# Performance work log

Hardware: AMD Instinct MI355X
Metric: run time of the kernel (lower is better)

## Reference

```python
"""Interleaved hybrid decoder trunk: 2 layers, short gated conv mixer / chunked causal spatial-gating mixer, each followed by a causal ConvFFN.

Inputs:
  x          (BATCH, SEQ, D_MODEL) float32 residual stream
  parameters stacked per mixer type (A: short-conv layers, B: spatial-gating layers) and per layer for the FFN.
Output:
  (BATCH, SEQ, D_MODEL) float32, after the final RMSNorm.
"""
import jax, jax.numpy as jnp
from jax import lax

D_MODEL = 2048
BATCH = 2
SEQ = 8192
DEPTH = 2

N_MIXERS = 2
CONV_WIDTH = 3
CHUNK = 128
SG_GROUPS = 8
SG_WIDTH = D_MODEL
D_FF = 5632
RMS_EPS = 1e-5
N_A = (DEPTH + 1) // 2
N_B = DEPTH // 2


def rmsnorm(x, g):
    xf = x.astype(jnp.float32)
    inv = lax.rsqrt(jnp.mean(xf * xf, axis=-1, keepdims=True) + RMS_EPS)
    return (xf * inv).astype(x.dtype) * g


def causal_dwconv3(x, w):
    """Depthwise causal conv over positions. x: (B,S,C), w: (3,C); y[t] = w0 x[t-2] + w1 x[t-1] + w2 x[t]."""
    s = x.shape[1]
    xp = jnp.pad(x, ((0, 0), (CONV_WIDTH - 1, 0), (0, 0)))
    return xp[:, :s] * w[0] + xp[:, 1:s + 1] * w[1] + xp[:, 2:s + 2] * w[2]


def short_conv_mixer(h, w_in, w_conv, w_out):
    """y = W_out( B * conv3( C * xs ) ), [B, C, xs] = W_in h."""
    bcx = jnp.einsum('bsd,de->bse', h, w_in)
    gb, gc, xs = jnp.split(bcx, 3, axis=-1)
    y = gb * causal_dwconv3(gc * xs, w_conv)
    return jnp.einsum('bsd,de->bse', y, w_out)


def spatial_gating_mixer(h, w_in, v_norm, w_s, b_s, w_out):
    """gMLP spatial gating inside 128-position chunks, causal (lower-triangular W_s per head group)."""
    bsz, s, _ = h.shape
    z = jax.nn.gelu(jnp.einsum('bsd,de->bse', h, w_in))
    u, v = jnp.split(z, 2, axis=-1)
    v = rmsnorm(v, v_norm)
    n_chunks = s // CHUNK
    vr = v.reshape(bsz, n_chunks, CHUNK, SG_GROUPS, SG_WIDTH // SG_GROUPS)
    mask = jnp.tril(jnp.ones((CHUNK, CHUNK), dtype=w_s.dtype))
    ws = w_s * mask
    mixed = jnp.einsum('hts,bnshc->bnthc', ws, vr) + b_s.T[None, None, :, :, None]
    gate = mixed.reshape(bsz, s, SG_WIDTH)
    return jnp.einsum('bsd,de->bse', u * gate, w_out)


def conv_ffn(h, w_up, conv_w, conv_b, w_down):
    """Gated MLP with a causal depthwise conv between up-projection and activation."""
    up = jnp.einsum('bsd,df->bsf', h, w_up)
    up = causal_dwconv3(up, conv_w) + conv_b
    g, a = jnp.split(up, 2, axis=-1)
    return jnp.einsum('bsf,fd->bsd', jax.nn.silu(g) * a, w_down)


def setup_inputs(seed: int = 0) -> dict:
    key = jax.random.key(seed)
    ks = jax.random.split(key, 20)
    f32 = jnp.float32
    D = D_MODEL
    def nrm(k, shape, scale):
        return jax.random.normal(k, shape, f32) * scale
    def gain(k, shape):
        return 1.0 + 0.02 * jax.random.normal(k, shape, f32)
    return {
        "x": nrm(ks[0], (BATCH, SEQ, D), 1.0),
        "a_norm": gain(ks[1], (N_A, D)),
        "a_in": nrm(ks[2], (N_A, D, 3 * D), D ** -0.5),
        "a_conv": nrm(ks[3], (N_A, CONV_WIDTH, D), CONV_WIDTH ** -0.5),
        "a_out": nrm(ks[4], (N_A, D, D), D ** -0.5),
        "b_norm": gain(ks[5], (N_B, D)),
        "b_in": nrm(ks[6], (N_B, D, 2 * SG_WIDTH), D ** -0.5),
        "b_vnorm": gain(ks[7], (N_B, SG_WIDTH)),
        "b_ws": nrm(ks[8], (N_B, SG_GROUPS, CHUNK, CHUNK), CHUNK ** -0.5),
        "b_bs": gain(ks[9], (N_B, SG_GROUPS, CHUNK)),
        "b_out": nrm(ks[10], (N_B, SG_WIDTH, D), SG_WIDTH ** -0.5),
        "f_norm": gain(ks[11], (DEPTH, D)),
        "f_up": nrm(ks[12], (DEPTH, D, 2 * D_FF), D ** -0.5),
        "f_conv_w": nrm(ks[13], (DEPTH, CONV_WIDTH, 2 * D_FF), CONV_WIDTH ** -0.5),
        "f_conv_b": nrm(ks[14], (DEPTH, 2 * D_FF), 0.01),
        "f_down": nrm(ks[15], (DEPTH, D_FF, D), D_FF ** -0.5),
        "final_norm": gain(ks[16], (D,)),
    }


def reference(x, a_norm, a_in, a_conv, a_out, b_norm, b_in, b_vnorm, b_ws, b_bs, b_out,
              f_norm, f_up, f_conv_w, f_conv_b, f_down, final_norm):
    for i in range(DEPTH):
        j = i // N_MIXERS
        if i % N_MIXERS == 0:
            h = rmsnorm(x, a_norm[j])
            x = x + short_conv_mixer(h, a_in[j], a_conv[j], a_out[j])
        else:
            h = rmsnorm(x, b_norm[j])
            x = x + spatial_gating_mixer(h, b_in[j], b_vnorm[j], b_ws[j], b_bs[j], b_out[j])
        h = rmsnorm(x, f_norm[i])
        x = x + conv_ffn(h, f_up[i], f_conv_w[i], f_conv_b[i], f_down[i])
    return rmsnorm(x, final_norm)
```

## Files before the change

### kernel.hip

```cpp
#include <hip/hip_runtime.h>
#include <hip/hip_cooperative_groups.h>
#include <cstdio>
namespace cg = cooperative_groups;

#define LAS __attribute__((address_space(3)))
typedef unsigned short bf16_t;
typedef short bf16x8 __attribute__((ext_vector_type(8)));
typedef float f32x4 __attribute__((ext_vector_type(4)));
typedef unsigned u32x4 __attribute__((ext_vector_type(4)));
typedef unsigned u32x2 __attribute__((ext_vector_type(2)));

constexpr int DM = 2048, SEQ = 8192, MROWS = 16384, DFF = 5632, NUP = 11264, NAIN = 6144, NBIN = 4096;
constexpr float RMS_EPS = 1e-5f;
constexpr size_t MiB = 1u << 20;
constexpr size_t OFF_SS = 0;
constexpr size_t OFF_BAR = 512 * 1024;
constexpr size_t OFF_W_AIN = 1 * MiB;
constexpr size_t OFF_W_AOUT = OFF_W_AIN + 24 * MiB;
constexpr size_t OFF_W_UP0 = OFF_W_AOUT + 8 * MiB;
constexpr size_t OFF_W_DN0 = OFF_W_UP0 + 44 * MiB;
constexpr size_t OFF_W_BIN = OFF_W_DN0 + 22 * MiB;
constexpr size_t OFF_W_BOUT = OFF_W_BIN + 16 * MiB;
constexpr size_t OFF_W_UP1 = OFF_W_BOUT + 8 * MiB;
constexpr size_t OFF_W_DN1 = OFF_W_UP1 + 44 * MiB;
constexpr size_t OFF_XB = OFF_W_DN1 + 22 * MiB;
constexpr size_t OFF_BIG = OFF_XB + 64 * MiB;
constexpr size_t OFF_SIDE = OFF_BIG + 192 * MiB;
constexpr size_t WS_NEED = OFF_SIDE + 22 * MiB;

constexpr int LDS_BYTES = 132096;

__device__ __forceinline__ unsigned cvt_pk_bf16(float lo, float hi) { unsigned r; asm volatile("v_cvt_pk_bf16_f32 %0, %1, %2" : "=v"(r) : "v"(lo), "v"(hi)); return r; }
__device__ __forceinline__ float bf_lo(unsigned w) { return __uint_as_float(w << 16); }
__device__ __forceinline__ float bf_hi(unsigned w) { return __uint_as_float(w & 0xffff0000u); }
__device__ __forceinline__ float wave_sum(float v) {
#pragma unroll
    for (int o = 1; o < 64; o <<= 1) v += __shfl_xor(v, o);
    return v;
}
__device__ __forceinline__ float fast_rcp(float x) { return __builtin_amdgcn_rcpf(x); }
__device__ __forceinline__ float gelu_tanh(float x) {
    const float u = 0.7978845608028654f * (x + 0.044715f * x * x * x);
    return x * fast_rcp(1.0f + __builtin_amdgcn_exp2f(-2.8853900817779268f * u));
}
__device__ __forceinline__ float silu(float x) { return x * fast_rcp(1.0f + __builtin_amdgcn_exp2f(-1.4426950408889634f * x)); }
__device__ __forceinline__ float inv_rms(float ss) { return __builtin_amdgcn_rsqf(ss * (1.0f / DM) + RMS_EPS); }


#define XB_TMO      128
#define XB_XCNT(j)  (256  + 64 * (j))
#define XB_XSUB(j)  (1280 + 64 * (j))
#define XB_XGEN(j)  (2304 + 64 * (j))
#define XB_TOP      3328
#define XB_TOPGEN   3392
#define XCD_BAR_WORDS 3456
#define XB_SPIN_CAP (1u << 22)
__device__ __forceinline__ unsigned xb_ld(unsigned* p)              { return __hip_atomic_load(p, __ATOMIC_RELAXED, __HIP_MEMORY_SCOPE_AGENT); }
__device__ __forceinline__ unsigned xb_add(unsigned* p, unsigned v) { return __hip_atomic_fetch_add(p, v, __ATOMIC_RELAXED, __HIP_MEMORY_SCOPE_AGENT); }
__device__ __forceinline__ unsigned xb_xcc_id() { return (unsigned)__builtin_amdgcn_s_getreg((3 << 11) | 20) & 0xFu; }
#define XB_SPIN(cond, bar) do { unsigned _sp = 0; while (cond) { __builtin_amdgcn_s_sleep(1); \
    if ((++_sp & 255u) == 0u) { if (xb_ld(&(bar)[XB_TMO])) break; if (_sp > XB_SPIN_CAP) { atomicAdd(&(bar)[XB_TMO], 1u); break; } } } } while (0)
struct XcdBarrier { unsigned* bar; unsigned x; volatile LAS unsigned* st; };
__device__ __forceinline__ XcdBarrier xcd_barrier_post(unsigned* bar, volatile LAS unsigned* st) {
    XcdBarrier b; b.bar = bar; b.x = xb_xcc_id(); b.st = st;
    if (threadIdx.x == 0) (void)xb_add(&bar[XB_XCNT(b.x)], 1u);
    return b;
}
__device__ __forceinline__ void xcd_barrier_complete(unsigned* bar, unsigned x, unsigned& nloc, unsigned& nx) {
    const unsigned G = gridDim.x * gridDim.y * gridDim.z;
    unsigned sum, cnt, mine, sp = 0u;
    for (;;) {
        sum = 0u; cnt = 0u; mine = 0u;
#pragma unroll
        for (unsigned j = 0; j < 16; ++j) { const unsigned c = xb_ld(&bar[XB_XCNT(j)]); sum += c; cnt += (c > 0u) ? 1u : 0u; mine = (j == x) ? c : mine; }
        if (sum == G) break;
        __builtin_amdgcn_s_sleep(1);
        if ((++sp & 255u) == 0u) { if (xb_ld(&bar[XB_TMO])) break; if (sp > XB_SPIN_CAP) { atomicAdd(&bar[XB_TMO], 1u); break; } }
    }
    nloc = mine > 0u ? mine : 1u; nx = cnt > 0u ? cnt : 1u;
}
__device__ __forceinline__ void xcd_barrier(const XcdBarrier& b) {
    asm volatile("s_waitcnt vmcnt(0)" ::: "memory");
    __syncthreads();
    if (threadIdx.x == 0) {
        unsigned* bar = b.bar;
        __builtin_amdgcn_s_waitcnt(0);
        unsigned nloc = b.st[0], nx = b.st[1];
        if (nloc == 0u) { xcd_barrier_complete(bar, b.x, nloc, nx); b.st[0] = nloc; b.st[1] = nx; }
        const unsigned old = xb_add(&bar[XB_XSUB(b.x)], 1u);
        const unsigned gen = old / nloc;
        if (old + 1u == (gen + 1u) * nloc) {
            __builtin_amdgcn_fence(__ATOMIC_RELEASE, "agent");
            asm volatile("s_waitcnt vmcnt(0)" ::: "memory");
            const unsigned og = xb_add(&bar[XB_TOP], 1u);
            const unsigned tg = og / nx;
            if (og + 1u == (tg + 1u) * nx) xb_add(&bar[XB_TOPGEN], 1u);
            else XB_SPIN(xb_ld(&bar[XB_TOPGEN]) == tg, bar);
            __builtin_amdgcn_fence(__ATOMIC_ACQUIRE, "agent");
            xb_add(&bar[XB_XGEN(b.x)], 1u);
            asm volatile("s_waitcnt vmcnt(0)" ::: "memory");
        } else {
            XB_SPIN(xb_ld(&bar[XB_XGEN(b.x)]) == gen, bar);
            __builtin_amdgcn_fence(__ATOMIC_ACQUIRE, "agent");
            asm volatile("s_waitcnt vmcnt(0)" ::: "memory");
        }
    }
    __syncthreads();
}

constexpr int BM = 256, BK = 64, HALF = 128, HTB = HALF * BK * 2, NXCD = 8, WGM = 4;
__device__ __forceinline__ int lds_byte(int r, int c) { const int st = (r >> 4) * 2 + (c >> 5), rr = r & 15, cc = c & 31, ob = rr * 64 + cc * 2; return st * 1024 + (ob ^ (((ob >> 9) & 1) << 5)); }
__device__ __forceinline__ void stage_rc(int b, int& R, int& C) { const int st = b / 1024, sb = b % 1024, swz = sb ^ (((sb >> 9) & 1) << 5); R = (st >> 1) * 16 + swz / 64; C = (st & 1) * 32 + (swz % 64) / 2; }
__device__ __forceinline__ int perm32(int rho) { const int n = rho >> 4, i = rho & 15; return 8 * (i >> 2) + 4 * n + (i & 3); }

struct Unit { int pm, pn; };
struct StaticOrder {
    int nM, nN, nwg, G, c;
    __device__ void init(int M, int N, int G_, int c_) { nM = M / BM; nN = N / BM; nwg = nM * nN; G = G_; c = c_; }
    __device__ bool next(int i, Unit& u) const {
        const long L = (long)i * G + c; if (L >= nwg) return false;
        int wgid = (int)L; { const int q = nwg / NXCD, r = nwg % NXCD, xcd = wgid % NXCD, off = wgid / NXCD; wgid = (xcd < r ? xcd * (q + 1) : r * (q + 1) + (xcd - r) * q) + off; }
        const int nig = WGM * nN, gid = wgid / nig, fm = gid * WGM, gsz = (nM - fm) < WGM ? (nM - fm) : WGM;
        u.pm = fm + ((wgid % nig) % gsz); u.pn = (wgid % nig) / gsz; return true;
    }
};

template <int MODE> struct Epi {
    bf16_t* O; int ldo; const float* ss_in; float* ss_out; const float* base; float* outf; bf16_t* xb; bf16_t* halo;
    __device__ __forceinline__ void operator()(const f32x4 (&acc)[2][2][4][2], const Unit& u, int wr, int wc, int fr, int fq) const {
        const int row0 = u.pm * BM + wr * 64 + fr, col0 = u.pn * BM + wc * 32 + 8 * fq;
#pragma unroll
        for (int ai = 0; ai < 2; ++ai)
#pragma unroll
            for (int m = 0; m < 4; ++m) {
                const int row = row0 + ai * HALF + m * 16;
                if (MODE != 3) {
                    const float inv = inv_rms(ss_in[row]);
                    float sq = 0.f;
#pragma unroll
                    for (int bj = 0; bj < 2; ++bj) {
                        f32x4 v0 = acc[ai][bj][m][0] * inv, v1 = acc[ai][bj][m][1] * inv;
                        if (MODE == 2) {
#pragma unroll
                            for (int j = 0; j < 4; ++j) { v0[j] = gelu_tanh(v0[j]); v1[j] = gelu_tanh(v1[j]); sq += v0[j] * v0[j] + v1[j] * v1[j]; }
                        }
                        u32x4 w; w.x = cvt_pk_bf16(v0[0], v0[1]); w.y = cvt_pk_bf16(v0[2], v0[3]); w.z = cvt_pk_bf16(v1[0], v1[1]); w.w = cvt_pk_bf16(v1[2], v1[3]);
                        *(u32x4*)(O + (size_t)row * ldo + col0 + bj * HALF) = w;
                    }
                    if (MODE == 2) {
                        if (u.pn >= 8) { sq += __shfl_xor(sq, 16); sq += __shfl_xor(sq, 32); if (fq == 0) atomicAdd(ss_out + row, sq); }
                    }
                } else {
                    float sq = 0.f;
#pragma unroll
                    for (int bj = 0; bj < 2; ++bj) {
                        const size_t off = (size_t)row * DM + col0 + bj * HALF;
                        const f32x4 b0 = *(const f32x4*)(base + off), b1 = *(const f32x4*)(base + off + 4);
                        const f32x4 v0 = acc[ai][bj][m][0] + b0, v1 = acc[ai][bj][m][1] + b1;
                        *(f32x4*)(outf + off) = v0; *(f32x4*)(outf + off + 4) = v1;
                        u32x4 w; w.x = cvt_pk_bf16(v0[0], v0[1]); w.y = cvt_pk_bf16(v0[2], v0[3]); w.z = cvt_pk_bf16(v1[0], v1[1]); w.w = cvt_pk_bf16(v1[2], v1[3]);
                        *(u32x4*)(xb + off) = w;
#pragma unroll
                        for (int j = 0; j < 4; ++j) sq += v0[j] * v0[j] + v1[j] * v1[j];
                    }
                    sq += __shfl_xor(sq, 16); sq += __shfl_xor(sq, 32);
                    if (fq == 0) atomicAdd(ss_out + row, sq);
                }
            }
    }
};


__device__ __forceinline__ float dpp_ror1(float v) { return __int_as_float(__builtin_amdgcn_update_dpp(0, __float_as_int(v), 0x121, 0xf, 0xf, false)); }
__device__ __forceinline__ float dpp_ror2(float v) { return __int_as_float(__builtin_amdgcn_update_dpp(0, __float_as_int(v), 0x122, 0xf, 0xf, false)); }
struct EpiFfn {
    bf16_t* act; const float* ss_in; const float* cw; const float* cb; float* side;
    __device__ __forceinline__ void operator()(const f32x4 (&acc)[2][2][4][2], const Unit& u, int wr, int wc, int fr, int fq) const {
        const int rbase = u.pm * BM + wr * 128 + fr, jg0 = u.pn * 128 + wc * 32 + 8 * fq, chunk = u.pm * 2 + wr;
        u32x2 P0[8];
#pragma unroll
        for (int n = 0; n < 2; ++n) {
            const int jg = jg0 + 4 * n;
            const f32x4 w0g = *(const f32x4*)(cw + jg), w1g = *(const f32x4*)(cw + NUP + jg), w2g = *(const f32x4*)(cw + 2 * NUP + jg), bg = *(const f32x4*)(cb + jg);
            const f32x4 w0a = *(const f32x4*)(cw + DFF + jg), w1a = *(const f32x4*)(cw + NUP + DFF + jg), w2a = *(const f32x4*)(cw + 2 * NUP + DFF + jg), ba = *(const f32x4*)(cb + DFF + jg);
            f32x4 pg = {0.f, 0.f, 0.f, 0.f}, pa = pg;
#pragma unroll
            for (int k = 0; k < 8; ++k) {
                const int ai = k >> 2, m = k & 3;
                const float inv = inv_rms(ss_in[rbase + k * 16]);
                const f32x4 ug = acc[ai][0][m][n] * inv, ua = acc[ai][1][m][n] * inv;
                if (k == 0) { if (fr < 2) { float* sp = side + (size_t)(chunk * 4 + fr) * NUP + jg; *(f32x4*)sp = ug; *(f32x4*)(sp + DFF) = ua; } }
                if (k == 7) { if (fr >= 14) { float* sp = side + (size_t)(chunk * 4 + fr - 12) * NUP + jg; *(f32x4*)sp = ug; *(f32x4*)(sp + DFF) = ua; } }
                float o[4];
#pragma unroll
                for (int e = 0; e < 4; ++e) {
                    const float p1g = dpp_ror1(fr == 15 ? pg[e] : ug[e]), p2g = dpp_ror2(fr >= 14 ? pg[e] : ug[e]);
                    const float p1a = dpp_ror1(fr == 15 ? pa[e] : ua[e]), p2a = dpp_ror2(fr >= 14 ? pa[e] : ua[e]);
                    const float cgv = w0g[e] * p2g + w1g[e] * p1g + w2g[e] * ug[e] + bg[e];
                    const float cav = w0a[e] * p2a + w1a[e] * p1a + w2a[e] * ua[e] + ba[e];
                    o[e] = silu(cgv) * cav;
                }
                u32x2 pk; pk.x = cvt_pk_bf16(o[0], o[1]); pk.y = cvt_pk_bf16(o[2], o[3]);
                if (n == 0) P0[k] = pk;
                else if (k > 0 || fr >= 2) { u32x4 w; w.x = P0[k].x; w.y = P0[k].y; w.z = pk.x; w.w = pk.y; *(u32x4*)(act + (size_t)(rbase + k * 16) * DFF + jg0) = w; }
                pg = ug; pa = ua;
                asm volatile("" ::: "memory");
            }
        }
    }
};
__device__ __forceinline__ void phase_ffn_fix(bf16_t* act, const float* side, const float* cw, const float* cb, int gtid, int NT) {
    for (int it = gtid; it < 128 * (DFF / 4); it += NT) {
        const int c = it / (DFF / 4), j = (it - c * (DFF / 4)) * 4;
        const float* s = side + (size_t)(c * 4) * NUP + j;
        const f32x4 g0 = *(const f32x4*)s, g1 = *(const f32x4*)(s + NUP), a0 = *(const f32x4*)(s + DFF), a1 = *(const f32x4*)(s + NUP + DFF);
        f32x4 gA = {0.f, 0.f, 0.f, 0.f}, gB = gA, aA = gA, aB = gA;
        if (c & 63) { const float* sp = s - 2 * NUP; gA = *(const f32x4*)sp; gB = *(const f32x4*)(sp + NUP); aA = *(const f32x4*)(sp + DFF); aB = *(const f32x4*)(sp + NUP + DFF); }
        const f32x4 w0g = *(const f32x4*)(cw + j), w1g = *(const f32x4*)(cw + NUP + j), w2g = *(const f32x4*)(cw + 2 * NUP + j), bg = *(const f32x4*)(cb + j);
        const f32x4 w0a = *(const f32x4*)(cw + DFF + j), w1a = *(const f32x4*)(cw + NUP + DFF + j), w2a = *(const f32x4*)(cw + 2 * NUP + DFF + j), ba = *(const f32x4*)(cb + DFF + j);
        float o0[4], o1[4];
#pragma unroll
        for (int e = 0; e < 4; ++e) {
            o0[e] = silu(w0g[e] * gA[e] + w1g[e] * gB[e] + w2g[e] * g0[e] + bg[e]) * (w0a[e] * aA[e] + w1a[e] * aB[e] + w2a[e] * a0[e] + ba[e]);
            o1[e] = silu(w0g[e] * gB[e] + w1g[e] * g0[e] + w2g[e] * g1[e] + bg[e]) * (w0a[e] * aB[e] + w1a[e] * a0[e] + w2a[e] * a1[e] + ba[e]);
        }
        u32x2 p0, p1; p0.x = cvt_pk_bf16(o0[0], o0[1]); p0.y = cvt_pk_bf16(o0[2], o0[3]); p1.x = cvt_pk_bf16(o1[0], o1[1]); p1.y = cvt_pk_bf16(o1[2], o1[3]);
        *(u32x2*)(act + (size_t)(c * 128) * DFF + j) = p0; *(u32x2*)(act + (size_t)(c * 128 + 1) * DFF + j) = p1;
    }
}

template <class EpiT, bool FFN = false>
__device__ __forceinline__ void gemm_phase(LAS unsigned char* lds, const bf16_t* A, int lda, const bf16_t* Bt, int Mg, int N, int K, const EpiT& E) {
    const int tid = threadIdx.x, wid = __builtin_amdgcn_readfirstlane(tid >> 6), lane = tid & 63, wr = wid >> 2, wc = wid & 3, fr = lane & 15, fq = lane >> 4;
    const int nt = K / BK;
    StaticOrder S; S.init(Mg, N, (int)gridDim.x, (int)blockIdx.x);
    unsigned voffA[2], voffB[2];
#pragma unroll
    for (int i = 0; i < 2; ++i) { int R, C; stage_rc(tid * 16 + i * 8192, R, C); const int Rb = (R & ~31) + perm32(R & 31);
        const int Ra = FFN ? ((R >> 6) * 128 + (R & 63)) : R;
        voffA[i] = (unsigned)(Ra * lda + C) * 2u; voffB[i] = (unsigned)(Rb * K + C) * 2u; }
    const size_t kstep = (size_t)(BK * 2);
    const size_t hstepA = (size_t)(FFN ? 64 : HALF) * lda * 2, hstepB = (size_t)(FFN ? DFF : HALF) * K * 2;
    const size_t tstepA = (size_t)BM * lda * 2, tstepB = (size_t)(FFN ? HALF : BM) * K * 2;
    const unsigned ldsw = (unsigned)wid * 1024u;
    const int aoff = lds_byte(wr * 64 + fr, fq * 8), boff = lds_byte(wc * 32 + fr, fq * 8);
#define PG8_SA(b, h) (((b) * 2 + (h)) * HTB)
#define PG8_SB(b, h) ((4 + (b) * 2 + (h)) * HTB)
#define PG8_STAGE(bufoff, gbase, voff) do { _Pragma("unroll") for (int _i = 0; _i < 2; ++_i) \
        __builtin_amdgcn_global_load_lds((const unsigned*)((const char*)(gbase) + (voff)[_i]), (LAS unsigned*)(lds + (bufoff) + ldsw + _i * 8192), 16, 0, 0); } while (0)
#define PG8_LDA(dst, b, h) do { _Pragma("unroll") for (int m = 0; m < 4; ++m) _Pragma("unroll") for (int k = 0; k < 2; ++k) dst[m][k] = *(const LAS bf16x8*)(lds + PG8_SA(b, h) + aoff + m * 2048 + k * 1024); } while (0)
#define PG8_LDB(dst, b, h) do { _Pragma("unroll") for (int n = 0; n < 2; ++n) _Pragma("unroll") for (int k = 0; k < 2; ++k) dst[n][k] = *(const LAS bf16x8*)(lds + PG8_SB(b, h) + boff + n * 2048 + k * 1024); } while (0)
#define PG8_MMA(ai, bj, At, Bt_) do { __builtin_amdgcn_s_setprio(1); _Pragma("unroll") for (int m = 0; m < 4; ++m) _Pragma("unroll") for (int n = 0; n < 2; ++n) _Pragma("unroll") for (int k = 0; k < 2; ++k) \
        acc[ai][bj][m][n] = __builtin_amdgcn_mfma_f32_16x16x32_bf16(Bt_[n][k], At[m][k], acc[ai][bj][m][n], 0, 0, 0); __builtin_amdgcn_s_setprio(0); } while (0)
#define PG8_WAIT_V(n) asm volatile("s_waitcnt vmcnt(" #n ")" ::: "memory")
#define PG8_WAIT_L(n) asm volatile("s_waitcnt lgkmcnt(" #n ")" ::: "memory")
#define PG8_BAR __builtin_amdgcn_s_barrier()
#define PG8_SCHED __builtin_amdgcn_sched_barrier(0)
    Unit cur, nxt; int ui = 0;
    if (!S.next(0, cur)) return;
    f32x4 acc[2][2][4][2];
#pragma unroll
    for (int a = 0; a < 2; ++a)
#pragma unroll
        for (int b = 0; b < 2; ++b)
#pragma unroll
            for (int m = 0; m < 4; ++m)
#pragma unroll
                for (int n = 0; n < 2; ++n) acc[a][b][m][n] = (f32x4){0.f, 0.f, 0.f, 0.f};
    bf16x8 At[4][2], B0[2][2], B1[2][2];
    const char* cA = (const char*)A + (size_t)cur.pm * tstepA; const char* cB = (const char*)Bt + (size_t)cur.pn * tstepB;
    PG8_STAGE(PG8_SB(0, 0), cB, voffB); PG8_STAGE(PG8_SA(0, 0), cA, voffA); PG8_STAGE(PG8_SB(0, 1), cB + hstepB, voffB); PG8_STAGE(PG8_SA(0, 1), cA + hstepA, voffA);
    if (wr == 1) PG8_BAR;
    PG8_WAIT_V(4); PG8_BAR;
    PG8_STAGE(PG8_SB(1, 0), cB + kstep, voffB); PG8_STAGE(PG8_SA(1, 0), cA + kstep, voffA); PG8_STAGE(PG8_SB(1, 1), cB + hstepB + kstep, voffB);
    PG8_WAIT_V(6); PG8_BAR;
    for (;;) {
        const bool has_next = S.next(ui + 1, nxt);
        const char* nA = has_next ? (const char*)A + (size_t)nxt.pm * tstepA : cA; const char* nB = has_next ? (const char*)Bt + (size_t)nxt.pn * tstepB : cB;
        for (int t = 0; t < nt; t += 2) {
            const bool last = (t == nt - 2);
            const char* a1 = cA + (size_t)(t + 1) * kstep;
            const char* a2 = last ? nA : cA + (size_t)(t + 2) * kstep; const char* b2 = last ? nB : cB + (size_t)(t + 2) * kstep;
            const char* a3 = a2 + kstep; const char* b3 = b2 + kstep;
            PG8_LDB(B0, 0, 0); PG8_SCHED; PG8_LDA(At, 0, 0); PG8_STAGE(PG8_SA(1, 1), a1 + hstepA, voffA);
            PG8_WAIT_L(8); PG8_BAR; PG8_WAIT_L(0); PG8_MMA(0, 0, At, B0); PG8_BAR; PG8_SCHED;
            PG8_LDB(B1, 0, 1); PG8_STAGE(PG8_SB(0, 0), b2, voffB);
            PG8_BAR; PG8_WAIT_L(0); PG8_MMA(0, 1, At, B1); PG8_BAR;
            PG8_LDA(At, 0, 1); PG8_STAGE(PG8_SA(0, 0), a2, voffA);
            PG8_BAR; PG8_WAIT_L(0); PG8_MMA(1, 0, At, B0); PG8_BAR; PG8_SCHED;
            PG8_STAGE(PG8_SB(0, 1), b2 + hstepB, voffB);
            PG8_WAIT_V(6); PG8_BAR; PG8_MMA(1, 1, At, B1); PG8_BAR;
            PG8_LDB(B0, 1, 0); PG8_SCHED; PG8_LDA(At, 1, 0); PG8_STAGE(PG8_SA(0, 1), a2 + hstepA, voffA);
            PG8_WAIT_L(8); PG8_BAR; PG8_WAIT_L(0); PG8_MMA(0, 0, At, B0); PG8_BAR; PG8_SCHED;
            PG8_LDB(B1, 1, 1); PG8_STAGE(PG8_SB(1, 0), b3, voffB);
            PG8_BAR; PG8_WAIT_L(0); PG8_MMA(0, 1, At, B1); PG8_BAR;
            PG8_LDA(At, 1, 1); PG8_STAGE(PG8_SA(1, 0), a3, voffA);
            PG8_BAR; PG8_WAIT_L(0); PG8_MMA(1, 0, At, B0); PG8_BAR; PG8_SCHED;
            PG8_STAGE(PG8_SB(1, 1), b3 + hstepB, voffB);
            PG8_WAIT_V(6); PG8_BAR; PG8_MMA(1, 1, At, B1); PG8_BAR;
        }
        E(acc, cur, wr, wc, fr, fq);
        if (!has_next) break;
#pragma unroll
        for (int a = 0; a < 2; ++a)
#pragma unroll
            for (int b = 0; b < 2; ++b)
#pragma unroll
                for (int m = 0; m < 4; ++m)
#pragma unroll
                    for (int n = 0; n < 2; ++n) acc[a][b][m][n] = (f32x4){0.f, 0.f, 0.f, 0.f};
        cur = nxt; cA = nA; cB = nB; ++ui;
    }
    PG8_WAIT_V(0);
    if (wr == 0) PG8_BAR;
    PG8_BAR;
#undef PG8_SA
#undef PG8_SB
#undef PG8_STAGE
#undef PG8_LDA
#undef PG8_LDB
#undef PG8_MMA
#undef PG8_WAIT_V
#undef PG8_WAIT_L
#undef PG8_BAR
#undef PG8_SCHED
}

__device__ __forceinline__ void p0_transpose_item(const float* W, int K, int N, bf16_t* WT, const float* gain, int item, int lane) {
    const int nblk = N / 64, kb = item / nblk, nb = item - kb * nblk, k0 = 64 * kb, n0 = 64 * nb;
    const float* src = W + (size_t)k0 * N + n0 + lane;
    float v[64];
#pragma unroll
    for (int i = 0; i < 64; ++i) v[i] = src[(size_t)i * N];
    if (gain) {
#pragma unroll
        for (int i = 0; i < 64; ++i) v[i] *= gain[k0 + i];
    }
    bf16_t* dst = WT + (size_t)(n0 + lane) * K + k0;
#pragma unroll
    for (int c = 0; c < 8; ++c) {
        u32x4 o; o.x = cvt_pk_bf16(v[8 * c], v[8 * c + 1]); o.y = cvt_pk_bf16(v[8 * c + 2], v[8 * c + 3]); o.z = cvt_pk_bf16(v[8 * c + 4], v[8 * c + 5]); o.w = cvt_pk_bf16(v[8 * c + 6], v[8 * c + 7]);
        *(u32x4*)(dst + 8 * c) = o;
    }
}

struct Params { const float* in[17]; float* out; unsigned char* ws; };

__device__ __forceinline__ void phase0(const Params& p, LAS unsigned char* lds, int gw, int NGW, int wave, int lane) {
    unsigned char* ws = p.ws;
    constexpr int I_AIN = (DM / 64) * (NAIN / 64), I_SQ = (DM / 64) * (DM / 64), I_UP = (DM / 64) * (NUP / 64), I_DN = (DFF / 64) * (DM / 64), I_BIN = (DM / 64) * (NBIN / 64);
    constexpr int NITEMS = I_AIN + 2 * I_SQ + 2 * I_UP + 2 * I_DN + I_BIN;
    for (int it = gw; it < NITEMS; it += NGW) {
        int r = it;
        if (r < I_AIN) { p0_transpose_item(p.in[2], DM, NAIN, (bf16_t*)(ws + OFF_W_AIN), p.in[1], r, lane); continue; } r -= I_AIN;
        if (r < I_SQ) { p0_transpose_item(p.in[4], DM, DM, (bf16_t*)(ws + OFF_W_AOUT), nullptr, r, lane); continue; } r -= I_SQ;
        if (r < I_UP) { p0_transpose_item(p.in[12], DM, NUP, (bf16_t*)(ws + OFF_W_UP0), p.in[11], r, lane); continue; } r -= I_UP;
        if (r < I_DN) { p0_transpose_item(p.in[15], DFF, DM, (bf16_t*)(ws + OFF_W_DN0), nullptr, r, lane); continue; } r -= I_DN;
        if (r < I_BIN) { p0_transpose_item(p.in[6], DM, NBIN, (bf16_t*)(ws + OFF_W_BIN), p.in[5], r, lane); continue; } r -= I_BIN;
        if (r < I_SQ) { p0_transpose_item(p.in[10], DM, DM, (bf16_t*)(ws + OFF_W_BOUT), nullptr, r, lane); continue; } r -= I_SQ;
        if (r < I_UP) { p0_transpose_item(p.in[12] + (size_t)DM * NUP, DM, NUP, (bf16_t*)(ws + OFF_W_UP1), p.in[11] + DM, r, lane); continue; } r -= I_UP;
        p0_transpose_item(p.in[15] + (size_t)DFF * DM, DFF, DM, (bf16_t*)(ws + OFF_W_DN1), nullptr, r, lane);
    }
    float* ss = (float*)(ws + OFF_SS);
    bf16_t* xb = (bf16_t*)(ws + OFF_XB);
    for (int m = gw; m < MROWS; m += NGW) {
        const f32x4* xr = (const f32x4*)(p.in[0] + (size_t)m * DM) + lane;
        f32x4 v[8]; float s = 0.f;
#pragma unroll
        for (int j = 0; j < 8; ++j) { v[j] = xr[64 * j]; s += (v[j][0] * v[j][0] + v[j][1] * v[j][1]) + (v[j][2] * v[j][2] + v[j][3] * v[j][3]); }
        s = wave_sum(s);
        u32x2* o = (u32x2*)(xb + (size_t)m * DM) + lane;
#pragma unroll
        for (int j = 0; j < 8; ++j) { u32x2 w; w.x = cvt_pk_bf16(v[j][0], v[j][1]); w.y = cvt_pk_bf16(v[j][2], v[j][3]); o[64 * j] = w; }
        if (lane == 0) ss[m] = s;
    }
    if (gw < 8) { unsigned* bw = (unsigned*)(ws + OFF_BAR); for (int i = gw * 64 + lane; i < 3456; i += 512) bw[i] = 0u; }
    for (int i = gw * 64 + lane; i < 5 * MROWS; i += NGW * 64) ss[MROWS + i] = 0.f;
}

__device__ __forceinline__ void phase_mixA(bf16_t* bcx, const float* cw, int gw, int NGW, int lane) {
    for (int it = gw; it < (MROWS / 32) * 4; it += NGW) {
        const int seg = it >> 2, cb = it & 3, t0 = seg * 32, j = cb * 512 + lane * 8;
        float w0[8], w1[8], w2[8], pm2[8], pm1[8];
#pragma unroll
        for (int q = 0; q < 2; ++q) { const f32x4 a = *(const f32x4*)(cw + j + 4 * q), b = *(const f32x4*)(cw + DM + j + 4 * q), c = *(const f32x4*)(cw + 2 * DM + j + 4 * q);
#pragma unroll
            for (int e = 0; e < 4; ++e) { w0[4 * q + e] = a[e]; w1[4 * q + e] = b[e]; w2[4 * q + e] = c[e]; } }
        if ((t0 & (SEQ - 1)) == 0) {
#pragma unroll
            for (int e = 0; e < 8; ++e) { pm2[e] = 0.f; pm1[e] = 0.f; }
        } else {
            const bf16_t* r2 = bcx + (size_t)(t0 - 2) * NAIN + j; const bf16_t* r1 = bcx + (size_t)(t0 - 1) * NAIN + j;
            const u32x4 c2 = *(const u32x4*)(r2 + DM), x2 = *(const u32x4*)(r2 + 2 * DM), c1 = *(const u32x4*)(r1 + DM), x1 = *(const u32x4*)(r1 + 2 * DM);
#pragma unroll
            for (int e = 0; e < 4; ++e) { pm2[2 * e] = bf_lo(c2[e]) * bf_lo(x2[e]); pm2[2 * e + 1] = bf_hi(c2[e]) * bf_hi(x2[e]); pm1[2 * e] = bf_lo(c1[e]) * bf_lo(x1[e]); pm1[2 * e + 1] = bf_hi(c1[e]) * bf_hi(x1[e]); }
        }
#pragma unroll 4
        for (int r = 0; r < 32; ++r) {
            bf16_t* rp = bcx + (size_t)(t0 + r) * NAIN + j;
            const u32x4 gb = *(const u32x4*)rp, gc = *(const u32x4*)(rp + DM), xs = *(const u32x4*)(rp + 2 * DM);
            float y[8];
#pragma unroll
            for (int e = 0; e < 4; ++e) {
                const float p0 = bf_lo(gc[e]) * bf_lo(xs[e]), p1 = bf_hi(gc[e]) * bf_hi(xs[e]);
                y[2 * e] = bf_lo(gb[e]) * (w0[2 * e] * pm2[2 * e] + w1[2 * e] * pm1[2 * e] + w2[2 * e] * p0);
                y[2 * e + 1] = bf_hi(gb[e]) * (w0[2 * e + 1] * pm2[2 * e + 1] + w1[2 * e + 1] * pm1[2 * e + 1] + w2[2 * e + 1] * p1);
                pm2[2 * e] = pm1[2 * e]; pm2[2 * e + 1] = pm1[2 * e + 1]; pm1[2 * e] = p0; pm1[2 * e + 1] = p1;
            }
            u32x4 w; w.x = cvt_pk_bf16(y[0], y[1]); w.y = cvt_pk_bf16(y[2], y[3]); w.z = cvt_pk_bf16(y[4], y[5]); w.w = cvt_pk_bf16(y[6], y[7]);
            *(u32x4*)rp = w;
        }
    }
}

__device__ __forceinline__ void phase_sg(LAS unsigned char* lds, bf16_t* z, const float* wsp, const float* bs, const float* gv, const float* ssv) {
    constexpr int LP = 136;
    LAS bf16_t* As = (LAS bf16_t*)lds;
    LAS bf16_t* Vt = (LAS bf16_t*)(lds + 128 * LP * 2);
    const int tid = threadIdx.x, wid = tid >> 6, lane = tid & 63, fr = lane & 15, fq = lane >> 4, tb = wid >> 2, cb = wid & 3;
    for (int it = blockIdx.x; it < (MROWS / 128) * 8; it += gridDim.x) {
        const int n = it >> 3, h = it & 7, r0 = n * 128, c0 = h * 256;
        {
            const int s4 = (tid & 31) * 4; float iv[4];
#pragma unroll
            for (int i = 0; i < 4; ++i) iv[i] = inv_rms(ssv[r0 + s4 + i]);
#pragma unroll
            for (int i2 = 0; i2 < 8; ++i2) { const int t = (tid >> 5) + i2 * 16; const f32x4 w = *(const f32x4*)(wsp + (size_t)(h * 128 + t) * 128 + s4);
                float a[4];
#pragma unroll
                for (int i = 0; i < 4; ++i) a[i] = (s4 + i <= t) ? w[i] * iv[i] : 0.f;
                u32x2 o; o.x = cvt_pk_bf16(a[0], a[1]); o.y = cvt_pk_bf16(a[2], a[3]);
                *(LAS u32x2*)(As + t * LP + s4) = o; }
        }
#pragma unroll
        for (int i2 = 0; i2 < 8; ++i2) {
            const int q = i2 * 512 + tid, s = q & 127, cc = q >> 7;
            const u32x4 v = *(const u32x4*)(z + (size_t)(r0 + s) * NBIN + DM + c0 + cc * 8);
#pragma unroll
            for (int i = 0; i < 4; ++i) { Vt[(cc * 8 + 2 * i) * LP + s] = (bf16_t)(v[i] & 0xffffu); Vt[(cc * 8 + 2 * i + 1) * LP + s] = (bf16_t)(v[i] >> 16); }
        }
        __syncthreads();
        f32x4 acc[4][4];
#pragma unroll
        for (int mi = 0; mi < 4; ++mi)
#pragma unroll
            for (int ni = 0; ni < 4; ++ni) acc[mi][ni] = (f32x4){0.f, 0.f, 0.f, 0.f};
#pragma unroll
        for (int ks = 0; ks < 4; ++ks) {
            bf16x8 a[4], b[4];
#pragma unroll
            for (int mi = 0; mi < 4; ++mi) a[mi] = *(const LAS bf16x8*)(As + (tb * 64 + mi * 16 + fr) * LP + ks * 32 + fq * 8);
#pragma unroll
            for (int ni = 0; ni < 4; ++ni) b[ni] = *(const LAS bf16x8*)(Vt + (cb * 64 + ni * 16 + fr) * LP + ks * 32 + fq * 8);
#pragma unroll
            for (int mi = 0; mi < 4; ++mi)
#pragma unroll
                for (int ni = 0; ni < 4; ++ni) acc[mi][ni] = __builtin_amdgcn_mfma_f32_16x16x32_bf16(b[ni], a[mi], acc[mi][ni], 0, 0, 0);
        }
#pragma unroll
        for (int mi = 0; mi < 4; ++mi) {
            const int t = tb * 64 + mi * 16 + fr; const float bias = bs[h * 128 + t];
#pragma unroll
            for (int ni = 0; ni < 4; ++ni) {
                const int c = cb * 64 + ni * 16 + 4 * fq;
                const f32x4 g = *(const f32x4*)(gv + c0 + c);
                bf16_t* up = z + (size_t)(r0 + t) * NBIN + c0 + c;
                const u32x2 uu = *(const u32x2*)up;
                const float o0 = bf_lo(uu.x) * (g[0] * acc[mi][ni][0] + bias), o1 = bf_hi(uu.x) * (g[1] * acc[mi][ni][1] + bias);
                const float o2 = bf_lo(uu.y) * (g[2] * acc[mi][ni][2] + bias), o3 = bf_hi(uu.y) * (g[3] * acc[mi][ni][3] + bias);
                u32x2 o; o.x = cvt_pk_bf16(o0, o1); o.y = cvt_pk_bf16(o2, o3);
                *(u32x2*)up = o;
            }
        }
        __syncthreads();
    }
}

__device__ __forceinline__ void phase_final(float* out, const float* ss, const float* g, int gw, int NGW, int lane) {
    for (int m = gw; m < MROWS; m += NGW) {
        const float inv = inv_rms(ss[m]);
        f32x4* xr = (f32x4*)(out + (size_t)m * DM) + lane; const f32x4* gr = (const f32x4*)g + lane;
#pragma unroll
        for (int j = 0; j < 8; ++j) { const f32x4 v = xr[64 * j]; const f32x4 gg = gr[64 * j]; xr[64 * j] = (v * inv) * gg; }
    }
}

__global__ void __launch_bounds__(512, 2) fwd_megakernel(Params p) {
    extern __shared__ __attribute__((aligned(16))) unsigned char lds_raw[];
    LAS unsigned char* lds = (LAS unsigned char*)lds_raw;
    cg::grid_group grid = cg::this_grid();
    const int tid = threadIdx.x, lane = tid & 63, wave = __builtin_amdgcn_readfirstlane(tid >> 6);
    const int gw = blockIdx.x * 8 + wave, NGW = gridDim.x * 8;
    unsigned char* ws = p.ws;
    float* ss = (float*)(ws + OFF_SS);
    float *ss0 = ss, *ss1 = ss + MROWS, *ss2 = ss + 2 * MROWS, *ssv = ss + 3 * MROWS, *ss3 = ss + 4 * MROWS, *ss4 = ss + 5 * MROWS;
    bf16_t* xb = (bf16_t*)(ws + OFF_XB);
    bf16_t* big = (bf16_t*)(ws + OFF_BIG);
    float* side = (float*)(ws + OFF_SIDE);
    float* out = p.out;

    volatile LAS unsigned* bst = (volatile LAS unsigned*)(lds + 131072);
    if (tid < 2) bst[tid] = 0u;
    phase0(p, lds, gw, NGW, wave, lane);
    grid.sync();
    const XcdBarrier xbar = xcd_barrier_post((unsigned*)(ws + OFF_BAR), bst);
#define GSYNC() xcd_barrier(xbar)
    { Epi<0> E{big, NAIN, ss0, nullptr, nullptr, nullptr, nullptr, nullptr};
      gemm_phase(lds, xb, DM, (const bf16_t*)(ws + OFF_W_AIN), MROWS, NAIN, DM, E); }
    GSYNC();
    phase_mixA(big, p.in[3], gw, NGW, lane);
    GSYNC();
    { Epi<3> E{nullptr, 0, nullptr, ss1, p.in[0], out, xb, nullptr};
      gemm_phase(lds, big, NAIN, (const bf16_t*)(ws + OFF_W_AOUT), MROWS, DM, DM, E); }
    GSYNC();
    { EpiFfn E{big, ss1, p.in[13], p.in[14], side};
      gemm_phase<EpiFfn, true>(lds, xb, DM, (const bf16_t*)(ws + OFF_W_UP0), MROWS, NUP, DM, E); }
    GSYNC();
    phase_ffn_fix(big, side, p.in[13], p.in[14], blockIdx.x * 512 + tid, gridDim.x * 512);
    GSYNC();
    { Epi<3> E{nullptr, 0, nullptr, ss2, out, out, xb, nullptr};
      gemm_phase(lds, big, DFF, (const bf16_t*)(ws + OFF_W_DN0), MROWS, DM, DFF, E); }
    GSYNC();
    { Epi<2> E{big, NBIN, ss2, ssv, nullptr, nullptr, nullptr, nullptr};
      gemm_phase(lds, xb, DM, (const bf16_t*)(ws + OFF_W_BIN), MROWS, NBIN, DM, E); }
    GSYNC();
    phase_sg(lds, big, p.in[8], p.in[9], p.in[7], ssv);
    GSYNC();
    { Epi<3> E{nullptr, 0, nullptr, ss3, out, out, xb, nullptr};
      gemm_phase(lds, big, NBIN, (const bf16_t*)(ws + OFF_W_BOUT), MROWS, DM, DM, E); }
    GSYNC();
    { EpiFfn E{big, ss3, p.in[13] + 3 * NUP, p.in[14] + NUP, side};
      gemm_phase<EpiFfn, true>(lds, xb, DM, (const bf16_t*)(ws + OFF_W_UP1), MROWS, NUP, DM, E); }
    GSYNC();
    phase_ffn_fix(big, side, p.in[13] + 3 * NUP, p.in[14] + NUP, blockIdx.x * 512 + tid, gridDim.x * 512);
    GSYNC();
    { Epi<3> E{nullptr, 0, nullptr, ss4, out, out, xb, nullptr};
      gemm_phase(lds, big, DFF, (const bf16_t*)(ws + OFF_W_DN1), MROWS, DM, DFF, E); }
    GSYNC();
    phase_final(out, ss4, p.in[16], gw, NGW, lane);
}

extern "C" void kernel_launch(void* const* d_in, const int* in_sizes, int n_in, void* d_out, int out_size, void* d_ws, size_t ws_size, hipStream_t stream) {
    static int grid_blocks = 0;
    if (grid_blocks == 0) {
        if (n_in != 17 || out_size != MROWS * DM || ws_size < WS_NEED) { fprintf(stderr, "kernel_launch: unexpected problem (n_in %d out %d ws %zu need %zu)\n", n_in, out_size, ws_size, (size_t)WS_NEED); grid_blocks = -1; return; }
        int dev = 0, cus = 0, per_cu = 0;
        hipGetDevice(&dev);
        hipDeviceGetAttribute(&cus, hipDeviceAttributeMultiprocessorCount, dev);
        if (hipFuncSetAttribute((const void*)fwd_megakernel, hipFuncAttributeMaxDynamicSharedMemorySize, LDS_BYTES) != hipSuccess) { fprintf(stderr, "kernel_launch: hipFuncSetAttribute failed\n"); grid_blocks = -1; return; }
        if (hipOccupancyMaxActiveBlocksPerMultiprocessor(&per_cu, (const void*)fwd_megakernel, 512, LDS_BYTES) != hipSuccess || per_cu < 1) { fprintf(stderr, "kernel_launch: occupancy query gave %d\n", per_cu); per_cu = 1; }
        (void)hipGetLastError();
        grid_blocks = cus * per_cu;
    }
    if (grid_blocks < 0) return;
    Params p{};
    for (int i = 0; i < 17; ++i) p.in[i] = (const float*)d_in[i];
    p.out = (float*)d_out; p.ws = (unsigned char*)d_ws;
    void* args[] = {&p};
    hipError_t e = hipLaunchCooperativeKernel((const void*)fwd_megakernel, dim3(grid_blocks), dim3(512), args, LDS_BYTES, stream);
    if (e != hipSuccess) fprintf(stderr, "cooperative launch failed: %s (grid %d)\n", hipGetErrorString(e), grid_blocks);
}
```

Before: 3.516 ms.

## Carry the intermediate residual stream in bf16 and hoist FFN epilogue RMS scaling

Adds an EpiRes epilogue for the residual-add GEMMs. It reads the base residual from the bf16 copy and writes only bf16, except the first layer (fp32 input) and the last layer (fp32 output). The goal is to cut the fp32 read and write traffic to the output buffer in each residual epilogue. The FFN epilogue now loads all row sum-of-squares up front, scales the accumulators once, and drops a compiler memory barrier. The risk is lower accuracy, since the residual stream is accumulated in bf16 across layers. An unused LDS pointer also raises the LDS allocation slightly.

Result: faster. 3.347 ms (-4.8%).

```diff
diff --git a/kernel.hip b/kernel.hip
--- a/kernel.hip
+++ b/kernel.hip
@@ -28,7 +28,7 @@
 constexpr size_t OFF_SIDE = OFF_BIG + 192 * MiB;
 constexpr size_t WS_NEED = OFF_SIDE + 22 * MiB;
 
-constexpr int LDS_BYTES = 132096;
+constexpr int LDS_BYTES = 131072 + 64 + 8 * 512;
 
 __device__ __forceinline__ unsigned cvt_pk_bf16(float lo, float hi) { unsigned r; asm volatile("v_cvt_pk_bf16_f32 %0, %1, %2" : "=v"(r) : "v"(lo), "v"(hi)); return r; }
 __device__ __forceinline__ float bf_lo(unsigned w) { return __uint_as_float(w << 16); }
@@ -127,7 +127,7 @@
 
 template <int MODE> struct Epi {
     bf16_t* O; int ldo; const float* ss_in; float* ss_out; const float* base; float* outf; bf16_t* xb; bf16_t* halo;
-    __device__ __forceinline__ void operator()(const f32x4 (&acc)[2][2][4][2], const Unit& u, int wr, int wc, int fr, int fq) const {
+    __device__ __forceinline__ void operator()(f32x4 (&acc)[2][2][4][2], const Unit& u, int wr, int wc, int fr, int fq) const {
         const int row0 = u.pm * BM + wr * 64 + fr, col0 = u.pn * BM + wc * 32 + 8 * fq;
 #pragma unroll
         for (int ai = 0; ai < 2; ++ai)
@@ -171,13 +171,54 @@
 };
 
 
+template <bool BASE_F32, bool OUT_F32> struct EpiRes {
+    const float* basef; float* outf; bf16_t* xb; float* ss_out;
+    __device__ __forceinline__ void operator()(f32x4 (&acc)[2][2][4][2], const Unit& u, int wr, int wc, int fr_in, int fq_in) const {
+        int fr = fr_in, fq = fq_in; asm volatile("" : "+v"(fr), "+v"(fq));
+        const int row0 = u.pm * BM + wr * 64 + fr, col0 = u.pn * BM + wc * 32 + 8 * fq;
+#pragma unroll
+        for (int ai = 0; ai < 2; ++ai)
+#pragma unroll
+            for (int m = 0; m < 4; ++m) {
+                const int row = row0 + ai * HALF + m * 16;
+                float sq = 0.f;
+#pragma unroll
+                for (int bj = 0; bj < 2; ++bj) {
+                    const size_t off = (size_t)row * DM + col0 + bj * HALF;
+                    f32x4 b0, b1;
+                    if (BASE_F32) { b0 = *(const f32x4*)(basef + off); b1 = *(const f32x4*)(basef + off + 4); }
+                    else { const u32x4 w = *(const u32x4*)(xb + off); b0 = (f32x4){bf_lo(w.x), bf_hi(w.x), bf_lo(w.y), bf_hi(w.y)}; b1 = (f32x4){bf_lo(w.z), bf_hi(w.z), bf_lo(w.w), bf_hi(w.w)}; }
+                    const f32x4 v0 = acc[ai][bj][m][0] + b0, v1 = acc[ai][bj][m][1] + b1;
+                    if (OUT_F32) { *(f32x4*)(outf + off) = v0; *(f32x4*)(outf + off + 4) = v1; }
+                    else { u32x4 w; w.x = cvt_pk_bf16(v0[0], v0[1]); w.y = cvt_pk_bf16(v0[2], v0[3]); w.z = cvt_pk_bf16(v1[0], v1[1]); w.w = cvt_pk_bf16(v1[2], v1[3]); *(u32x4*)(xb + off) = w; }
+#pragma unroll
+                    for (int j = 0; j < 4; ++j) sq += v0[j] * v0[j] + v1[j] * v1[j];
+                }
+                sq += __shfl_xor(sq, 16); sq += __shfl_xor(sq, 32);
+                if (fq == 0) atomicAdd(ss_out + row, sq);
+            }
+    }
+};
+
 __device__ __forceinline__ float dpp_ror1(float v) { return __int_as_float(__builtin_amdgcn_update_dpp(0, __float_as_int(v), 0x121, 0xf, 0xf, false)); }
 __device__ __forceinline__ float dpp_ror2(float v) { return __int_as_float(__builtin_amdgcn_update_dpp(0, __float_as_int(v), 0x122, 0xf, 0xf, false)); }
 struct EpiFfn {
-    bf16_t* act; const float* ss_in; const float* cw; const float* cb; float* side;
-    __device__ __forceinline__ void operator()(const f32x4 (&acc)[2][2][4][2], const Unit& u, int wr, int wc, int fr, int fq) const {
+    bf16_t* act; const float* ss_in; const float* cw; const float* cb; float* side; LAS float* invl;
+    __device__ __forceinline__ void operator()(f32x4 (&acc)[2][2][4][2], const Unit& u, int wr, int wc, int fr_in, int fq_in) const {
+        int fr = fr_in, fq = fq_in; asm volatile("" : "+v"(fr), "+v"(fq));
         const int rbase = u.pm * BM + wr * 128 + fr, jg0 = u.pn * 128 + wc * 32 + 8 * fq, chunk = u.pm * 2 + wr;
         u32x2 P0[8];
+        {
+            float inv[8];
+#pragma unroll
+            for (int k = 0; k < 8; ++k) inv[k] = ss_in[rbase + k * 16];
+#pragma unroll
+            for (int k = 0; k < 8; ++k) { const float s = inv_rms(inv[k]);
+#pragma unroll
+                for (int bj = 0; bj < 2; ++bj)
+#pragma unroll
+                    for (int n = 0; n < 2; ++n) acc[k >> 2][bj][k & 3][n] *= s; }
+        }
 #pragma unroll
         for (int n = 0; n < 2; ++n) {
             const int jg = jg0 + 4 * n;
@@ -187,8 +228,7 @@
 #pragma unroll
             for (int k = 0; k < 8; ++k) {
                 const int ai = k >> 2, m = k & 3;
-                const float inv = inv_rms(ss_in[rbase + k * 16]);
-                const f32x4 ug = acc[ai][0][m][n] * inv, ua = acc[ai][1][m][n] * inv;
+                const f32x4 ug = acc[ai][0][m][n], ua = acc[ai][1][m][n];
                 if (k == 0) { if (fr < 2) { float* sp = side + (size_t)(chunk * 4 + fr) * NUP + jg; *(f32x4*)sp = ug; *(f32x4*)(sp + DFF) = ua; } }
                 if (k == 7) { if (fr >= 14) { float* sp = side + (size_t)(chunk * 4 + fr - 12) * NUP + jg; *(f32x4*)sp = ug; *(f32x4*)(sp + DFF) = ua; } }
                 float o[4];
@@ -204,7 +244,6 @@
                 if (n == 0) P0[k] = pk;
                 else if (k > 0 || fr >= 2) { u32x4 w; w.x = P0[k].x; w.y = P0[k].y; w.z = pk.x; w.w = pk.y; *(u32x4*)(act + (size_t)(rbase + k * 16) * DFF + jg0) = w; }
                 pg = ug; pa = ua;
-                asm volatile("" ::: "memory");
             }
         }
     }
@@ -510,15 +549,15 @@
     GSYNC();
     phase_mixA(big, p.in[3], gw, NGW, lane);
     GSYNC();
-    { Epi<3> E{nullptr, 0, nullptr, ss1, p.in[0], out, xb, nullptr};
+    { EpiRes<true, false> E{p.in[0], nullptr, xb, ss1};
       gemm_phase(lds, big, NAIN, (const bf16_t*)(ws + OFF_W_AOUT), MROWS, DM, DM, E); }
     GSYNC();
-    { EpiFfn E{big, ss1, p.in[13], p.in[14], side};
+    { EpiFfn E{big, ss1, p.in[13], p.in[14], side, (LAS float*)(lds + 131072 + 64) + wave * 128};
       gemm_phase<EpiFfn, true>(lds, xb, DM, (const bf16_t*)(ws + OFF_W_UP0), MROWS, NUP, DM, E); }
     GSYNC();
     phase_ffn_fix(big, side, p.in[13], p.in[14], blockIdx.x * 512 + tid, gridDim.x * 512);
     GSYNC();
-    { Epi<3> E{nullptr, 0, nullptr, ss2, out, out, xb, nullptr};
+    { EpiRes<false, false> E{nullptr, nullptr, xb, ss2};
       gemm_phase(lds, big, DFF, (const bf16_t*)(ws + OFF_W_DN0), MROWS, DM, DFF, E); }
     GSYNC();
     { Epi<2> E{big, NBIN, ss2, ssv, nullptr, nullptr, nullptr, nullptr};
@@ -526,15 +565,15 @@
     GSYNC();
     phase_sg(lds, big, p.in[8], p.in[9], p.in[7], ssv);
     GSYNC();
-    { Epi<3> E{nullptr, 0, nullptr, ss3, out, out, xb, nullptr};
+    { EpiRes<false, false> E{nullptr, nullptr, xb, ss3};
       gemm_phase(lds, big, NBIN, (const bf16_t*)(ws + OFF_W_BOUT), MROWS, DM, DM, E); }
     GSYNC();
-    { EpiFfn E{big, ss3, p.in[13] + 3 * NUP, p.in[14] + NUP, side};
+    { EpiFfn E{big, ss3, p.in[13] + 3 * NUP, p.in[14] + NUP, side, (LAS float*)(lds + 131072 + 64) + wave * 128};
       gemm_phase<EpiFfn, true>(lds, xb, DM, (const bf16_t*)(ws + OFF_W_UP1), MROWS, NUP, DM, E); }
     GSYNC();
     phase_ffn_fix(big, side, p.in[13] + 3 * NUP, p.in[14] + NUP, blockIdx.x * 512 + tid, gridDim.x * 512);
     GSYNC();
-    { Epi<3> E{nullptr, 0, nullptr, ss4, out, out, xb, nullptr};
+    { EpiRes<false, true> E{nullptr, out, xb, ss4};
       gemm_phase(lds, big, DFF, (const bf16_t*)(ws + OFF_W_DN1), MROWS, DM, DFF, E); }
     GSYNC();
     phase_final(out, ss4, p.in[16], gw, NGW, lane);
```
